# Kernel tuning notes

Measured on AMD Instinct MI355X. Metric: run time of the kernel, lower is better.

The kernel has to match this reference:

```python
"""One inference step of a 4-layer hybrid decoder trunk (RWKV-7 time mixing || chunked causal gMLP spatial gating).

Each layer: h -> RMSNorm -> ONE combined input projection whose columns are partitioned into
  RWKV-7 branch : r, k, v (D_R each), decay low-rank down (R_W), in-context-rate low-rank down (R_A)
                  [these columns pass through a learned width-2 token shift], SiLU gate (D_R)
  SGU branch    : u, v (D_G each), SiLU gate (D_G)
  merge gates   : gate_a, gate_b (D_MODEL each)
RWKV-7 branch: wkv7 per-token recurrence S_t = S_{t-1}(diag(w_t) - kk_t (kk_t*a_t)^T) + v_t k_t^T, y_t = S_t r_t,
  per-head group norm + bonus term, times SiLU gate, projected to D_MODEL.
SGU branch: u * (W_s LN(v) + b) with W_s a lower-triangular 128x128 position-mixing matrix per channel group
  applied inside 128-aligned chunks, times SiLU gate, projected to D_MODEL.
Merge: sigmoid(gate_a)*A + sigmoid(gate_b)*B, then one output projection, residual add. Final RMSNorm.

Inputs:
  x_prompt    (BATCH, SEQ, D_MODEL)      new sequences, positions 0..SEQ-1
  x_sample    (DEC_BATCH, DEC_SEQ, D_MODEL) new tokens at positions PAST_LEN..PAST_LEN+DEC_SEQ-1
  state_wkv   (DEPTH, DEC_BATCH, H_R, HEAD, HEAD)  RWKV-7 matrix state (value x key) per layer
  state_shift (DEPTH, DEC_BATCH, 1, D_SHIFT)       last pre-shift row of the token-shifted projection columns
  + weights (stacked over DEPTH).
Output tuple:
  y_prompt          (BATCH, SEQ, D_MODEL)
  y_sample          (DEC_BATCH, DEC_SEQ, D_MODEL)
  new_wkv_prompt    (DEPTH, BATCH, H_R, HEAD, HEAD)
  new_shift_prompt  (DEPTH, BATCH, 1, D_SHIFT)
  new_wkv_sample    (DEPTH, DEC_BATCH, H_R, HEAD, HEAD)
  new_shift_sample  (DEPTH, DEC_BATCH, 1, D_SHIFT)
  new_chunk_v_sample(DEPTH, DEC_BATCH, DEC_SEQ, D_G)  normalised SGU v rows of the new chunk
"""
import jax, jax.numpy as jnp
from jax import lax

D_MODEL = 2048
BATCH = 4
SEQ = 2048
DEPTH = 4
DEC_BATCH = 128
DEC_SEQ = 8

HEAD = 64
D_R = D_MODEL // 2
H_R = D_R // HEAD
R_W = 64
R_A = 64
D_SHIFT = 3 * D_R + R_W + R_A
CHUNK = 128
D_G = D_MODEL // 2
N_GROUPS = 8
GW = D_G // N_GROUPS
N_IN = D_SHIFT + D_R + 3 * D_G + 2 * D_MODEL
RMS_EPS = 1e-6
LN_EPS = 1e-5
GN_EPS = 64e-5


def rms_norm(x, g):
    xf = x.astype(jnp.float32)
    y = xf * lax.rsqrt(jnp.mean(xf * xf, axis=-1, keepdims=True) + RMS_EPS)
    return (y * g).astype(x.dtype)


def layer_norm(x, g, b):
    xf = x.astype(jnp.float32)
    mu = jnp.mean(xf, axis=-1, keepdims=True)
    var = jnp.mean(jnp.square(xf - mu), axis=-1, keepdims=True)
    return ((xf - mu) * lax.rsqrt(var + LN_EPS) * g + b).astype(x.dtype)


def wkv7_scan(S0, r, w, k, v, a, b):
    """Per-token RWKV-7 recurrence. r,w,k,v,a,b: (B,T,H,HEAD) f32; S0: (B,H,HEAD_v,HEAD_k)."""
    def step(S, inp):
        r_t, w_t, k_t, v_t, a_t, b_t = inp
        Sa = jnp.einsum('bhvk,bhk->bhv', S, a_t)
        S = S * w_t[:, :, None, :] + Sa[..., None] * b_t[:, :, None, :] + v_t[..., None] * k_t[:, :, None, :]
        y = jnp.einsum('bhvk,bhk->bhv', S, r_t)
        return S, y
    xs = tuple(jnp.swapaxes(t, 0, 1) for t in (r, w, k, v, a, b))
    S, ys = lax.scan(step, S0, xs)
    return S, jnp.swapaxes(ys, 0, 1)


def chunk_spatial_mix(vn, sgu_w, sgu_b):
    """Causal chunked position mixing. vn: (B,T,D_G); chunks of CHUNK start at multiples of CHUNK.
    T is either a multiple of CHUNK (prompt) or < CHUNK (first rows of a new chunk, sample)."""
    Bn, T, _ = vn.shape
    L = CHUNK if T % CHUNK == 0 else T
    C = T // L
    vr = vn.reshape(Bn, C, L, N_GROUPS, GW)
    mask = jnp.tril(jnp.ones((L, L), vn.dtype))
    Wm = sgu_w[:, :L, :L] * mask
    s = jnp.einsum('gts,bcsgd->bctgd', Wm, vr) + jnp.transpose(sgu_b[:, :L])[None, None, :, :, None]
    return s.reshape(Bn, T, D_G)


def mixer_layer(h, shift_prev, S0, norm_g, w_in, shift_mu, w0, w2, a0, a2, k_k, k_a, r_k,
                lnx_g, lnx_b, sgu_ln_g, sgu_ln_b, sgu_w, sgu_b, w_proj_a, w_proj_b, w_out):
    Bn, T, _ = h.shape
    xn = rms_norm(h, norm_g)
    z = xn @ w_in
    zs = z[..., :D_SHIFT]
    zs_prev = jnp.concatenate([shift_prev.astype(z.dtype), zs[:, :-1]], axis=1)
    zs_mix = zs + (zs_prev - zs) * shift_mu
    new_shift = zs[:, -1:]
    r, k, v, wd, ad = jnp.split(zs_mix, [D_R, 2 * D_R, 3 * D_R, 3 * D_R + R_W], axis=-1)
    g_r, u, vg, g_g, gate_a, gate_b = jnp.split(
        z[..., D_SHIFT:], [D_R, D_R + D_G, D_R + 2 * D_G, D_R + 3 * D_G, D_R + 3 * D_G + D_MODEL], axis=-1)

    f32 = jnp.float32
    r, k, v, wd, ad = (t.astype(f32) for t in (r, k, v, wd, ad))
    w_log = -jax.nn.softplus(-(w0 + jnp.tanh(wd) @ w2)) - 0.5
    decay = jnp.exp(-jnp.exp(w_log))
    a_gate = jax.nn.sigmoid(a0 + ad @ a2)
    kk = (k * k_k).reshape(Bn, T, H_R, HEAD)
    kk = kk / jnp.maximum(jnp.linalg.norm(kk, axis=-1, keepdims=True), 1e-12)
    k = k * (1.0 + (a_gate - 1.0) * k_a)
    hs = lambda t: t.reshape(Bn, T, H_R, HEAD)
    rh, kh, vh, ah = hs(r), hs(k), hs(v), hs(a_gate)
    S, y = wkv7_scan(S0.astype(f32), rh, hs(decay), kh, vh, -kk, kk * ah)
    mu = jnp.mean(y, axis=-1, keepdims=True)
    var = jnp.mean(jnp.square(y - mu), axis=-1, keepdims=True)
    y = (y - mu) * lax.rsqrt(var + GN_EPS) * lnx_g.reshape(H_R, HEAD) + lnx_b.reshape(H_R, HEAD)
    y = y + jnp.sum(rh * kh * r_k, axis=-1, keepdims=True) * vh
    y = y.reshape(Bn, T, D_R).astype(h.dtype)
    ya = (y * jax.nn.silu(g_r)) @ w_proj_a

    vn = layer_norm(vg, sgu_ln_g, sgu_ln_b)
    s = chunk_spatial_mix(vn, sgu_w, sgu_b)
    yb = (u * s * jax.nn.silu(g_g)) @ w_proj_b

    m = jax.nn.sigmoid(gate_a) * ya + jax.nn.sigmoid(gate_b) * yb
    return h + m @ w_out, new_shift, S, vn


def setup_inputs(seed: int = 0) -> dict:
    key = jax.random.key(seed)
    ks = jax.random.split(key, 32)
    nrm = lambda k, shape, s: jax.random.normal(k, shape, jnp.float32) * s
    return {
        "x_prompt": nrm(ks[0], (BATCH, SEQ, D_MODEL), 1.0),
        "x_sample": nrm(ks[1], (DEC_BATCH, DEC_SEQ, D_MODEL), 1.0),
        "state_wkv": nrm(ks[2], (DEPTH, DEC_BATCH, H_R, HEAD, HEAD), 0.3),
        "state_shift": nrm(ks[3], (DEPTH, DEC_BATCH, 1, D_SHIFT), 1.0),
        "norm_g": 1.0 + nrm(ks[4], (DEPTH, D_MODEL), 0.05),
        "w_in": nrm(ks[5], (DEPTH, D_MODEL, N_IN), D_MODEL ** -0.5),
        "shift_mu": jax.random.uniform(ks[6], (DEPTH, D_SHIFT), jnp.float32, 0.1, 0.9),
        "w0": nrm(ks[7], (DEPTH, D_R), 0.5),
        "w2": nrm(ks[8], (DEPTH, R_W, D_R), 0.5 * R_W ** -0.5),
        "a0": nrm(ks[9], (DEPTH, D_R), 0.1),
        "a2": nrm(ks[10], (DEPTH, R_A, D_R), R_A ** -0.5),
        "k_k": 0.85 + nrm(ks[11], (DEPTH, D_R), 0.05),
        "k_a": 1.0 + nrm(ks[12], (DEPTH, D_R), 0.05),
        "r_k": nrm(ks[13], (DEPTH, H_R, HEAD), 0.1),
        "lnx_g": 1.0 + nrm(ks[14], (DEPTH, D_R), 0.05),
        "lnx_b": nrm(ks[15], (DEPTH, D_R), 0.02),
        "sgu_ln_g": 1.0 + nrm(ks[16], (DEPTH, D_G), 0.05),
        "sgu_ln_b": nrm(ks[17], (DEPTH, D_G), 0.02),
        "sgu_w": nrm(ks[18], (DEPTH, N_GROUPS, CHUNK, CHUNK), CHUNK ** -0.5),
        "sgu_b": 1.0 + nrm(ks[19], (DEPTH, N_GROUPS, CHUNK), 0.1),
        "w_proj_a": nrm(ks[20], (DEPTH, D_R, D_MODEL), D_R ** -0.5),
        "w_proj_b": nrm(ks[21], (DEPTH, D_G, D_MODEL), D_G ** -0.5),
        "w_out": nrm(ks[22], (DEPTH, D_MODEL, D_MODEL), D_MODEL ** -0.5),
        "final_norm_g": 1.0 + nrm(ks[23], (D_MODEL,), 0.05),
    }


def reference(x_prompt, x_sample, state_wkv, state_shift, norm_g, w_in, shift_mu, w0, w2, a0, a2,
              k_k, k_a, r_k, lnx_g, lnx_b, sgu_ln_g, sgu_ln_b, sgu_w, sgu_b, w_proj_a, w_proj_b,
              w_out, final_norm_g):
    hp, hs = x_prompt, x_sample
    wkv_p, shift_p, wkv_s, shift_s, chunk_v_s = [], [], [], [], []
    shift0 = jnp.zeros((BATCH, 1, D_SHIFT), x_prompt.dtype)
    S0 = jnp.zeros((BATCH, H_R, HEAD, HEAD), jnp.float32)
    for l in range(DEPTH):
        lp = (norm_g[l], w_in[l], shift_mu[l], w0[l], w2[l], a0[l], a2[l], k_k[l], k_a[l], r_k[l],
              lnx_g[l], lnx_b[l], sgu_ln_g[l], sgu_ln_b[l], sgu_w[l], sgu_b[l],
              w_proj_a[l], w_proj_b[l], w_out[l])
        hp, sh_p, S_p, _ = mixer_layer(hp, shift0, S0, *lp)
        hs, sh_s, S_s, vn_s = mixer_layer(hs, state_shift[l], state_wkv[l], *lp)
        wkv_p.append(S_p)
        shift_p.append(sh_p)
        wkv_s.append(S_s.astype(state_wkv.dtype))
        shift_s.append(sh_s.astype(state_shift.dtype))
        chunk_v_s.append(vn_s)
    y_prompt = rms_norm(hp, final_norm_g)
    y_sample = rms_norm(hs, final_norm_g)
    return (y_prompt, y_sample, jnp.stack(wkv_p), jnp.stack(shift_p), jnp.stack(wkv_s),
            jnp.stack(shift_s), jnp.stack(chunk_v_s))
```

## Files before the change

### kernel.hip

```cpp
#include <hip/hip_runtime.h>
#include <hip/hip_cooperative_groups.h>
#include <cstdio>
namespace cg = cooperative_groups;

#ifndef MK_SINGLE
#define MK_SINGLE 1
#endif

#define LAS __attribute__((address_space(3)))
typedef unsigned short bf16_t;
typedef short bf16x8 __attribute__((ext_vector_type(8)));
typedef float f32x4 __attribute__((ext_vector_type(4)));
typedef float f32x2 __attribute__((ext_vector_type(2)));
typedef unsigned u32x4 __attribute__((ext_vector_type(4)));
typedef unsigned u32x2 __attribute__((ext_vector_type(2)));

constexpr int DM = 2048, DEPTH = 4;
constexpr int MP = 8192, MS = 1024, MT = 9216;
constexpr int DSH = 3200;
constexpr int NP = 11520;
constexpr int NIN = 11392;
constexpr int C_R = 0, C_K = 1024, C_V = 2048, C_WD = 3072, C_AD = 3136, C_GR = 3200, C_U = 4224, C_VG = 5248, C_GG = 6272, C_GA = 7296, C_GB = 9344;
constexpr size_t O_YP = 0, O_WKVP = 18874368, O_SHP = 19922944, O_WKVS = 19974144, O_SHS = 53528576, O_CV = 55166976;
constexpr int NPHASE = 1 + 7 * DEPTH;

constexpr int XCD_BAR_WORDS_C = 3456;
struct Params { const float* in[24]; float* out; char* ws; };
constexpr size_t al256(size_t x) { return (x + 255) & ~(size_t)255; }
constexpr size_t WS_WINT = 0;
constexpr size_t WS_PABT = WS_WINT + al256((size_t)DEPTH * NP * DM * 2);
constexpr size_t WS_WOT = WS_PABT + al256((size_t)DEPTH * DM * DM * 2);
constexpr size_t WS_XN = WS_WOT + al256((size_t)DEPTH * DM * DM * 2);
constexpr size_t WS_Z = WS_XN + al256((size_t)MT * DM * 2);
constexpr size_t WS_VNT = WS_Z + al256((size_t)MT * NP * 2);
constexpr size_t WS_VNTS = WS_VNT + al256((size_t)64 * 1024 * 128 * 2);
constexpr size_t WS_YAB = WS_VNTS + al256((size_t)128 * 1024 * 8 * 2);
constexpr size_t WS_M = WS_YAB + al256((size_t)MT * DM * 2);
constexpr size_t WS_H = WS_M + al256((size_t)MT * DM * 2);
constexpr size_t WS_REC = WS_H + al256((size_t)MT * DM * 4);
constexpr int RECF = 256;
constexpr size_t WS_YBUF = WS_REC + al256((size_t)MT * 16 * RECF * 4);
constexpr size_t WS_W2T = WS_YBUF + al256((size_t)MT * 1024 * 4);
constexpr size_t WS_A2T = WS_W2T + al256((size_t)DEPTH * 1024 * 64 * 2);
constexpr size_t WS_BAR = WS_A2T + al256((size_t)DEPTH * 1024 * 64 * 2);
constexpr size_t WS_END = WS_BAR + al256((size_t)XCD_BAR_WORDS_C * 4);
#define P_X_PROMPT (p.in[0])
#define P_X_SAMPLE (p.in[1])
#define P_STATE_WKV (p.in[2])
#define P_STATE_SHIFT (p.in[3])
#define P_NORM_G (p.in[4])
#define P_W_IN (p.in[5])
#define P_SHIFT_MU (p.in[6])
#define P_W0 (p.in[7])
#define P_W2 (p.in[8])
#define P_A0 (p.in[9])
#define P_A2 (p.in[10])
#define P_K_K (p.in[11])
#define P_K_A (p.in[12])
#define P_R_K (p.in[13])
#define P_LNX_G (p.in[14])
#define P_LNX_B (p.in[15])
#define P_SGU_LN_G (p.in[16])
#define P_SGU_LN_B (p.in[17])
#define P_SGU_W (p.in[18])
#define P_SGU_B (p.in[19])
#define P_W_PROJ_A (p.in[20])
#define P_W_PROJ_B (p.in[21])
#define P_W_OUT (p.in[22])
#define P_FINAL_G (p.in[23])
#define P_WINT ((bf16_t*)(p.ws + WS_WINT))
#define P_PABT ((bf16_t*)(p.ws + WS_PABT))
#define P_WOT ((bf16_t*)(p.ws + WS_WOT))
#define P_XN ((bf16_t*)(p.ws + WS_XN))
#define P_Z ((bf16_t*)(p.ws + WS_Z))
#define P_VNT ((bf16_t*)(p.ws + WS_VNT))
#define P_VNTS ((bf16_t*)(p.ws + WS_VNTS))
#define P_YAB ((bf16_t*)(p.ws + WS_YAB))
#define P_M ((bf16_t*)(p.ws + WS_M))
#define P_H ((float*)(p.ws + WS_H))
#define P_REC ((float*)(p.ws + WS_REC))
#define P_YBUF ((float*)(p.ws + WS_YBUF))
#define P_W2T ((bf16_t*)(p.ws + WS_W2T))
#define P_A2T ((bf16_t*)(p.ws + WS_A2T))

extern __shared__ __attribute__((aligned(16))) unsigned char smem_raw[];

__device__ __forceinline__ int otid() { int t = threadIdx.x; asm volatile("" : "+v"(t)); return t; }
__device__ __forceinline__ float bf2f(bf16_t v) { return __uint_as_float(((unsigned)v) << 16); }
__device__ __forceinline__ float bflo(unsigned v) { return __uint_as_float(v << 16); }
__device__ __forceinline__ float bfhi(unsigned v) { return __uint_as_float(v & 0xffff0000u); }
__device__ __forceinline__ unsigned pk_bf16(float lo, float hi) { unsigned r; asm("v_cvt_pk_bf16_f32 %0, %1, %2" : "=v"(r) : "v"(lo), "v"(hi)); return r; }
template <int CTRL> __device__ __forceinline__ float dppf(float x) { return __int_as_float(__builtin_amdgcn_update_dpp(0, __float_as_int(x), CTRL, 0xF, 0xF, true)); }
__device__ __forceinline__ float red16(float x) { x += dppf<0xB1>(x); x += dppf<0x4E>(x); x += dppf<0x141>(x); x += dppf<0x140>(x); return x; }
__device__ __forceinline__ void red16x2(float& x, float& y) { x += dppf<0xB1>(x); y += dppf<0xB1>(y); x += dppf<0x4E>(x); y += dppf<0x4E>(y); x += dppf<0x141>(x); y += dppf<0x141>(y); x += dppf<0x140>(x); y += dppf<0x140>(y); }
__device__ __forceinline__ float red32(float x) { x = red16(x); x += __shfl_xor(x, 16); return x; }
__device__ __forceinline__ float red64(float x) { x = red16(x); x += __shfl_xor(x, 16); x += __shfl_xor(x, 32); return x; }
__device__ __forceinline__ float sigmoidf_(float x) { return __builtin_amdgcn_rcpf(1.f + __expf(-x)); }
__device__ __forceinline__ float tanhf_(float x) { const float e = __expf(2.f * fminf(fmaxf(x, -15.f), 15.f)); return 1.f - 2.f * __builtin_amdgcn_rcpf(1.f + e); }
__device__ __forceinline__ float siluf_(float x) { return x * __builtin_amdgcn_rcpf(1.f + __expf(-x)); }

namespace pg8 {
constexpr int BM = 256, BK = 64, HALF = 128, HTB = HALF * BK * 2, STAGE_BYTES = 8 * HTB, NXCD = 8, WGM = 8;
__device__ __forceinline__ int lds_byte(int r, int c) { const int st = (r >> 4) * 2 + (c >> 5), rr = r & 15, cc = c & 31, ob = rr * 64 + cc * 2; return st * 1024 + (ob ^ (((ob >> 9) & 1) << 5)); }
__device__ __forceinline__ void stage_rc(int b, int& R, int& C) { const int st = b / 1024, sb = b % 1024, swz = sb ^ (((sb >> 9) & 1) << 5); R = (st >> 1) * 16 + swz / 64; C = (st & 1) * 32 + (swz % 64) / 2; }
__device__ __forceinline__ int perm32(int rho) { const int n = rho >> 4, i = rho & 15; return 8 * (i >> 2) + 4 * n + (i & 3); }
struct Unit { int pm, pn, seg; };
struct Gemm { const bf16_t* A; const bf16_t* Bt; int M, N, K; };
struct StaticOrder {
    int nM, nN, nwg, G, c;
    __device__ void init(int M, int N, int G_, int c_, int split_ = 0) { nM = M / BM; nN = N / BM; nwg = nM * nN; G = G_; c = c_; split = split_; }
    int split;
    __device__ bool next(int i, Unit& u) const {
        u.seg = split ? (i & 1) : 0; if (split) i >>= 1;
        const long L = (long)i * G + c; if (L >= nwg) return false;
        int wgid = (int)L; { const int q = nwg / NXCD, r = nwg % NXCD, xcd = wgid % NXCD, off = wgid / NXCD; wgid = (xcd < r ? xcd * (q + 1) : r * (q + 1) + (xcd - r) * q) + off; }
        const int nig = WGM * nN, gid = wgid / nig, fm = gid * WGM, gsz = (nM - fm) < WGM ? (nM - fm) : WGM;
        u.pm = fm + ((wgid % nig) % gsz); u.pn = (wgid % nig) / gsz; return true;
    }
};

template <class Epi, class Sched>
__device__ __forceinline__ void gemm_phase(LAS unsigned char* lds, const Gemm g, const Sched& S, const Epi& E) {
    const int tid = otid(), wid = __builtin_amdgcn_readfirstlane(tid >> 6), lane = tid & 63, wr = wid >> 2, wc = wid & 3, fr = lane & 15, fq = lane >> 4;
    const int ld = g.K, nt = Epi::SPLIT2 ? g.K / BK / 2 : g.K / BK;
    const size_t segstep = (size_t)nt * BK * 2;
    unsigned voffA[2], voffB[2];
#pragma unroll
    for (int i = 0; i < 2; ++i) { int R, C; stage_rc(tid * 16 + i * 8192, R, C); const int Rb = Epi::PERM ? ((R & ~31) + perm32(R & 31)) : R;
        voffA[i] = (unsigned)(R * ld + C) * 2u; voffB[i] = (unsigned)(Rb * ld + C) * 2u; }
    const size_t kstep = (size_t)(BK * 2);
    const size_t hstep = (size_t)HALF * ld * 2;
    const size_t tstep = 2 * hstep;
    const unsigned ldsw = (unsigned)wid * 1024u;
    const int aoff = lds_byte(wr * 64 + fr, fq * 8), boff = lds_byte(wc * 32 + fr, fq * 8);
#define PG8_SA(b, h) (((b) * 2 + (h)) * HTB)
#define PG8_SB(b, h) ((4 + (b) * 2 + (h)) * HTB)
#define PG8_STAGE(bufoff, gbase, voff) do { _Pragma("unroll") for (int _i = 0; _i < 2; ++_i) \
        __builtin_amdgcn_global_load_lds((const unsigned*)((const char*)(gbase) + (voff)[_i]), (LAS unsigned*)(lds + (bufoff) + ldsw + _i * 8192), 16, 0, 0); } while (0)
#define PG8_LDA(dst, b, h) do { _Pragma("unroll") for (int m = 0; m < 4; ++m) _Pragma("unroll") for (int k = 0; k < 2; ++k) dst[m][k] = *(const LAS bf16x8*)(lds + PG8_SA(b, h) + aoff + m * 2048 + k * 1024); } while (0)
#define PG8_LDB(dst, b, h) do { _Pragma("unroll") for (int n = 0; n < 2; ++n) _Pragma("unroll") for (int k = 0; k < 2; ++k) dst[n][k] = *(const LAS bf16x8*)(lds + PG8_SB(b, h) + boff + n * 2048 + k * 1024); } while (0)
#define PG8_MMA(ai, bj, At, Bt) do { __builtin_amdgcn_s_setprio(1); _Pragma("unroll") for (int m = 0; m < 4; ++m) _Pragma("unroll") for (int n = 0; n < 2; ++n) _Pragma("unroll") for (int k = 0; k < 2; ++k) \
        acc[ai][bj][m][n] = __builtin_amdgcn_mfma_f32_16x16x32_bf16(Bt[n][k], At[m][k], acc[ai][bj][m][n], 0, 0, 0); __builtin_amdgcn_s_setprio(0); } while (0)
#define PG8_WAIT_V(n) asm volatile("s_waitcnt vmcnt(" #n ")" ::: "memory")
#define PG8_WAIT_L(n) asm volatile("s_waitcnt lgkmcnt(" #n ")" ::: "memory")
#define PG8_BAR __builtin_amdgcn_s_barrier()
#define PG8_SCHED __builtin_amdgcn_sched_barrier(0)
    Unit cur, nxt; int ui = 0;
    if (!S.next(0, cur)) return;
    f32x4 acc[2][2][4][2];
#pragma unroll
    for (int a = 0; a < 2; ++a)
#pragma unroll
        for (int b = 0; b < 2; ++b)
#pragma unroll
            for (int m = 0; m < 4; ++m)
#pragma unroll
                for (int n = 0; n < 2; ++n) acc[a][b][m][n] = (f32x4){0.f, 0.f, 0.f, 0.f};
    bf16x8 At[4][2], B0[2][2], B1[2][2];
    const char* cA = (const char*)g.A + (size_t)cur.pm * tstep + (Epi::SPLIT2 ? cur.seg * segstep : 0); const char* cB = (const char*)g.Bt + (size_t)cur.pn * tstep + (Epi::SPLIT2 ? cur.seg * segstep : 0);
    PG8_STAGE(PG8_SB(0, 0), cB, voffB); PG8_STAGE(PG8_SA(0, 0), cA, voffA); PG8_STAGE(PG8_SB(0, 1), cB + hstep, voffB); PG8_STAGE(PG8_SA(0, 1), cA + hstep, voffA);
    if (wr == 1) PG8_BAR;
    PG8_WAIT_V(4); PG8_BAR;
    PG8_STAGE(PG8_SB(1, 0), cB + kstep, voffB); PG8_STAGE(PG8_SA(1, 0), cA + kstep, voffA); PG8_STAGE(PG8_SB(1, 1), cB + hstep + kstep, voffB);
    PG8_WAIT_V(6); PG8_BAR;
    for (;;) {
        const bool has_next = S.next(ui + 1, nxt);
        const char* nA = has_next ? (const char*)g.A + (size_t)nxt.pm * tstep + (Epi::SPLIT2 ? nxt.seg * segstep : 0) : cA; const char* nB = has_next ? (const char*)g.Bt + (size_t)nxt.pn * tstep + (Epi::SPLIT2 ? nxt.seg * segstep : 0) : cB;
        for (int t = 0; t < nt; t += 2) {
            const bool last = (t == nt - 2);
            const char* a1 = cA + (size_t)(t + 1) * kstep;
            const char* a2 = last ? nA : cA + (size_t)(t + 2) * kstep; const char* b2 = last ? nB : cB + (size_t)(t + 2) * kstep;
            const char* a3 = a2 + kstep; const char* b3 = b2 + kstep;
            PG8_LDB(B0, 0, 0); PG8_SCHED; PG8_LDA(At, 0, 0); PG8_STAGE(PG8_SA(1, 1), a1 + hstep, voffA);
            PG8_WAIT_L(8); PG8_BAR; PG8_WAIT_L(0); PG8_MMA(0, 0, At, B0); PG8_BAR; PG8_SCHED;
            PG8_LDB(B1, 0, 1); PG8_STAGE(PG8_SB(0, 0), b2, voffB);
            PG8_BAR; PG8_WAIT_L(0); PG8_MMA(0, 1, At, B1); PG8_BAR;
            PG8_LDA(At, 0, 1); PG8_STAGE(PG8_SA(0, 0), a2, voffA);
            PG8_BAR; PG8_WAIT_L(0); PG8_MMA(1, 0, At, B0); PG8_BAR; PG8_SCHED;
            PG8_STAGE(PG8_SB(0, 1), b2 + hstep, voffB);
            PG8_WAIT_V(6); PG8_BAR; PG8_MMA(1, 1, At, B1); PG8_BAR;
            PG8_LDB(B0, 1, 0); PG8_SCHED; PG8_LDA(At, 1, 0); PG8_STAGE(PG8_SA(0, 1), a2 + hstep, voffA);
            PG8_WAIT_L(8); PG8_BAR; PG8_WAIT_L(0); PG8_MMA(0, 0, At, B0); PG8_BAR; PG8_SCHED;
            PG8_LDB(B1, 1, 1); PG8_STAGE(PG8_SB(1, 0), b3, voffB);
            PG8_BAR; PG8_WAIT_L(0); PG8_MMA(0, 1, At, B1); PG8_BAR;
            PG8_LDA(At, 1, 1); PG8_STAGE(PG8_SA(1, 0), a3, voffA);
            PG8_BAR; PG8_WAIT_L(0); PG8_MMA(1, 0, At, B0); PG8_BAR; PG8_SCHED;
            PG8_STAGE(PG8_SB(1, 1), b3 + hstep, voffB);
            PG8_WAIT_V(6); PG8_BAR; PG8_MMA(1, 1, At, B1); PG8_BAR;
        }
        E(acc, cur, wr, wc, fr, fq);
        if (!has_next) break;
        if (!(Epi::SPLIT2 && cur.seg == 0))
#pragma unroll
        for (int a = 0; a < 2; ++a)
#pragma unroll
            for (int b = 0; b < 2; ++b)
#pragma unroll
                for (int m = 0; m < 4; ++m)
#pragma unroll
                    for (int n = 0; n < 2; ++n) acc[a][b][m][n] = (f32x4){0.f, 0.f, 0.f, 0.f};
        cur = nxt; cA = nA; cB = nB; ++ui;
    }
    PG8_WAIT_V(0);
    if (wr == 0) PG8_BAR;
    PG8_BAR;
#undef PG8_SA
#undef PG8_SB
#undef PG8_STAGE
#undef PG8_LDA
#undef PG8_LDB
#undef PG8_MMA
#undef PG8_WAIT_V
#undef PG8_WAIT_L
#undef PG8_BAR
#undef PG8_SCHED
}
}

struct EpiZ {
    static constexpr bool PERM = true, SPLIT2 = false;
    bf16_t* Z;
    __device__ __forceinline__ void operator()(f32x4 (&acc)[2][2][4][2], const pg8::Unit& u, int wr, int wc, int fr, int fq) const {
        const int row0 = u.pm * 256 + wr * 64 + fr, col0 = u.pn * 256 + wc * 32 + 8 * fq;
#pragma unroll
        for (int ai = 0; ai < 2; ++ai)
#pragma unroll
            for (int m = 0; m < 4; ++m) { bf16_t* rowp = Z + (size_t)(row0 + ai * 128 + m * 16) * NP + col0;
#pragma unroll
                for (int bj = 0; bj < 2; ++bj) { const f32x4 v0 = acc[ai][bj][m][0], v1 = acc[ai][bj][m][1];
                    u32x4 o; o[0] = pk_bf16(v0[0], v0[1]); o[1] = pk_bf16(v0[2], v0[3]); o[2] = pk_bf16(v1[0], v1[1]); o[3] = pk_bf16(v1[2], v1[3]);
                    *(u32x4*)(rowp + bj * 128) = o; } }
    }
};
struct EpiMerge {
    static constexpr bool PERM = true, SPLIT2 = true;
    const bf16_t* Z; bf16_t* Mo;
    __device__ __forceinline__ void mid(f32x4 (&acc)[2][2][4][2], const pg8::Unit& u, int wr, int wc, int fr, int fq) const {
        const int row0 = u.pm * 256 + wr * 64 + fr, col0 = u.pn * 256 + wc * 32 + 8 * fq;
#pragma unroll
        for (int ai = 0; ai < 2; ++ai)
#pragma unroll
            for (int m = 0; m < 4; ++m) { const bf16_t* zr = Z + (size_t)(row0 + ai * 128 + m * 16) * NP + col0;
#pragma unroll
                for (int bj = 0; bj < 2; ++bj) { const u32x4 ga = *(const u32x4*)(zr + C_GA + bj * 128), gb = *(const u32x4*)(zr + C_GB + bj * 128);
#pragma unroll
                    for (int q = 0; q < 4; ++q) { const float a0 = bflo(ga[q]), a1 = bfhi(ga[q]), b0 = bflo(gb[q]), b1 = bfhi(gb[q]);
                        const float r0 = (1.f + __expf(-b0)) * __builtin_amdgcn_rcpf(1.f + __expf(-a0)), r1 = (1.f + __expf(-b1)) * __builtin_amdgcn_rcpf(1.f + __expf(-a1));
                        acc[ai][bj][m][q >> 1][(q & 1) * 2] *= r0; acc[ai][bj][m][q >> 1][(q & 1) * 2 + 1] *= r1; } } }
    }
    __device__ __forceinline__ void fin(f32x4 (&acc)[2][2][4][2], const pg8::Unit& u, int wr, int wc, int fr, int fq) const {
        const int row0 = u.pm * 256 + wr * 64 + fr, col0 = u.pn * 256 + wc * 32 + 8 * fq;
#pragma unroll
        for (int ai = 0; ai < 2; ++ai)
#pragma unroll
            for (int m = 0; m < 4; ++m) { const size_t r = (size_t)(row0 + ai * 128 + m * 16); const bf16_t* zr = Z + r * NP + col0; bf16_t* mo = Mo + r * DM + col0;
#pragma unroll
                for (int bj = 0; bj < 2; ++bj) { const u32x4 gb = *(const u32x4*)(zr + C_GB + bj * 128); u32x4 o;
#pragma unroll
                    for (int q = 0; q < 4; ++q) { const float s0 = sigmoidf_(bflo(gb[q])), s1 = sigmoidf_(bfhi(gb[q]));
                        o[q] = pk_bf16(acc[ai][bj][m][q >> 1][(q & 1) * 2] * s0, acc[ai][bj][m][q >> 1][(q & 1) * 2 + 1] * s1); }
                    *(u32x4*)(mo + bj * 128) = o; } }
    }
    __device__ __forceinline__ void operator()(f32x4 (&acc)[2][2][4][2], const pg8::Unit& u, int wr, int wc, int fr, int fq) const {
        if (u.seg == 0) mid(acc, u, wr, wc, fr, fq); else fin(acc, u, wr, wc, fr, fq);
    }
};
struct EpiOut {
    static constexpr bool PERM = false, SPLIT2 = false;
    const float* hp; const float* hs; float* Ho;
    __device__ __forceinline__ void operator()(f32x4 (&acc)[2][2][4][2], const pg8::Unit& u, int wr, int wc, int fr, int fq) const {
        const int row0 = u.pm * 256 + wr * 64 + fr, col0 = u.pn * 256 + wc * 32 + 4 * fq;
        const float* src = (u.pm < 32) ? hp + (size_t)row0 * DM : hs + (size_t)(row0 - MP) * DM;
#pragma unroll
        for (int ai = 0; ai < 2; ++ai)
#pragma unroll
            for (int m = 0; m < 4; ++m) { const size_t ro = (size_t)(ai * 128 + m * 16) * DM + col0; float* dst = Ho + (size_t)row0 * DM + ro;
#pragma unroll
                for (int bj = 0; bj < 2; ++bj)
#pragma unroll
                    for (int n = 0; n < 2; ++n) { const f32x4 o = *(const f32x4*)(src + ro + bj * 128 + n * 16) + acc[ai][bj][m][n]; *(f32x4*)(dst + bj * 128 + n * 16) = o; } }
    }
};

__device__ __forceinline__ void conv_unit(const float* __restrict__ W, int K, int N, int Npad, bf16_t* __restrict__ Wt, int ldt, int unit, int lane) {
    const int nnb = Npad >> 6; const int kb = unit / nnb, nb = unit - kb * nnb;
    const int n = nb * 64 + lane, k0 = kb * 64;
    bf16_t* dst = Wt + (size_t)n * ldt + k0;
    if (n < N) {
        const float* src = W + (size_t)k0 * N + n;
        float v[64];
#pragma unroll
        for (int j = 0; j < 64; ++j) v[j] = src[(size_t)j * N];
#pragma unroll
        for (int kk = 0; kk < 64; kk += 8) { u32x4 o; o[0] = pk_bf16(v[kk], v[kk + 1]); o[1] = pk_bf16(v[kk + 2], v[kk + 3]); o[2] = pk_bf16(v[kk + 4], v[kk + 5]); o[3] = pk_bf16(v[kk + 6], v[kk + 7]);
            *(u32x4*)(dst + kk) = o; }
    } else {
#pragma unroll
        for (int kk = 0; kk < 64; kk += 8) *(u32x4*)(dst + kk) = (u32x4){0u, 0u, 0u, 0u};
    }
}
__device__ void phase_convert(const Params& p, int l, int gw, int nw) {
    const int lane = otid() & 63;
    constexpr int U_IN = (NP / 64) * 32, U_P = 32 * 16, U_O = 32 * 32, U_L = U_IN + 2 * U_P + U_O;
    for (int u = gw; u < U_L; u += nw) {
        int r = u;
        if (r < U_IN) conv_unit(P_W_IN + (size_t)l * DM * NIN, DM, NIN, NP, P_WINT + (size_t)l * NP * DM, DM, r, lane);
        else if ((r -= U_IN) < U_P) conv_unit(P_W_PROJ_A + (size_t)l * 1024 * DM, 1024, DM, DM, P_PABT + (size_t)l * DM * DM, DM, r, lane);
        else if ((r -= U_P) < U_P) conv_unit(P_W_PROJ_B + (size_t)l * 1024 * DM, 1024, DM, DM, P_PABT + (size_t)l * DM * DM + 1024, DM, r, lane);
        else { r -= U_P; conv_unit(P_W_OUT + (size_t)l * DM * DM, DM, DM, DM, P_WOT + (size_t)l * DM * DM, DM, r, lane); }
    }
}

__device__ void phase_rmsnorm(const float* hp, const float* hs, const float* g, bf16_t* obf, float* of32) {
    const int lane = otid() & 63, gw = blockIdx.x * 8 + (otid() >> 6), nw = gridDim.x * 8;
    for (int row = gw; row < MT; row += nw) {
        const f32x4* x = (const f32x4*)(row < MP ? hp + (size_t)row * DM : hs + (size_t)(row - MP) * DM);
        f32x4 v[8]; float ss = 0.f;
#pragma unroll
        for (int i = 0; i < 8; ++i) { v[i] = x[lane + 64 * i]; ss += v[i][0] * v[i][0] + v[i][1] * v[i][1] + v[i][2] * v[i][2] + v[i][3] * v[i][3]; }
        ss = red64(ss);
        const float rstd = rsqrtf(ss * (1.f / DM) + 1e-6f);
#pragma unroll
        for (int i = 0; i < 8; ++i) { const f32x4 gg = ((const f32x4*)g)[lane + 64 * i]; const f32x4 o = v[i] * rstd * gg;
            if (obf) { u32x2 w; w[0] = pk_bf16(o[0], o[1]); w[1] = pk_bf16(o[2], o[3]); *(u32x2*)(obf + (size_t)row * DM + (lane + 64 * i) * 4) = w; }
            else *(f32x4*)(of32 + (size_t)row * DM + (lane + 64 * i) * 4) = o; }
    }
}

__device__ void phase_prep(const Params& p, int l) {
    LAS float* sm = (LAS float*)smem_raw;
    LAS bf16_t* twb = (LAS bf16_t*)sm;
    LAS bf16_t* adb = twb + 16 * 72;
    LAS float* red = sm + 1152;
    LAS float* lwla = sm + 2048;
    const int tid = otid(), lane = tid & 63, wv = tid >> 6;
    const int c = tid * 2;
    const float* mu = P_SHIFT_MU + l * DSH;
    for (int i = tid; i < 2 * 8 * 72 / 2; i += 512) { const int m_ = i / 288, r_ = i % 288; ((LAS unsigned*)(twb + m_ * 16 * 72 + 8 * 72))[r_] = 0u; }
    for (int item = blockIdx.x; item < MT / 8; item += gridDim.x) {
        const int row0 = item * 8;
        const bool samp = row0 >= MP;
        const int sb = (row0 - MP) >> 3, pb = row0 >> 11, t0 = row0 & 2047;
        const bf16_t* zr = P_Z + (size_t)row0 * NP;
        const float* sprev = P_STATE_SHIFT + (size_t)(l * 128 + (samp ? sb : 0)) * DSH;
        const bool zprev = (!samp) && (t0 == 0);
        {
            const int j = tid & 127, col = C_WD + j, tp = tid >> 7;
            const float m_ = mu[col];
#pragma unroll
            for (int tt = 0; tt < 2; ++tt) { const int t = tp * 2 + tt;
                const float cur = bf2f(zr[(size_t)t * NP + col]);
                float prv;
                if (t == 0) prv = samp ? sprev[col] : (zprev ? 0.f : bf2f(*(zr + col - NP))); else prv = bf2f(zr[(size_t)(t - 1) * NP + col]);
                const float mix = cur + (prv - cur) * m_;
                if (j < 64) twb[t * 72 + j] = (bf16_t)(pk_bf16(tanhf_(mix), 0.f) & 0xffffu); else adb[t * 72 + j - 64] = (bf16_t)(pk_bf16(mix, 0.f) & 0xffffu); }
        }
        unsigned vgw[8];
#pragma unroll
        for (int t = 0; t < 8; ++t) vgw[t] = *(const unsigned*)(zr + (size_t)t * NP + C_VG + c);
        float rm[8][2], km[8][2], vm[8][2];
#pragma unroll
        for (int sec = 0; sec < 3; ++sec) { const int col = sec * 1024 + c;
            float p0, p1;
            if (samp) { const f32x2 s2 = *(const f32x2*)(sprev + col); p0 = s2[0]; p1 = s2[1]; }
            else if (zprev) { p0 = 0.f; p1 = 0.f; }
            else { const unsigned w = *(const unsigned*)(zr + col - NP); p0 = bflo(w); p1 = bfhi(w); }
            const f32x2 m2 = *(const f32x2*)(mu + col);
#pragma unroll
            for (int t = 0; t < 8; ++t) { const unsigned w = *(const unsigned*)(zr + (size_t)t * NP + col); const float c0 = bflo(w), c1 = bfhi(w);
                const float x0 = c0 + (p0 - c0) * m2[0], x1 = c1 + (p1 - c1) * m2[1];
                if (sec == 0) { rm[t][0] = x0; rm[t][1] = x1; } else if (sec == 1) { km[t][0] = x0; km[t][1] = x1; } else { vm[t][0] = x0; vm[t][1] = x1; }
                p0 = c0; p1 = c1; } }
        __syncthreads();
        {
            const int fr = lane & 15, fq = lane >> 4;
            bf16x8 aw[2], aa[2];
#pragma unroll
            for (int ks = 0; ks < 2; ++ks) { aw[ks] = *(const LAS bf16x8*)(twb + fr * 72 + ks * 32 + fq * 8); aa[ks] = *(const LAS bf16x8*)(adb + fr * 72 + ks * 32 + fq * 8); }
            const bf16_t* w2t = P_W2T + ((size_t)l * 1024 + wv * 128 + fr) * 64 + fq * 8;
            const bf16_t* a2t = P_A2T + ((size_t)l * 1024 + wv * 128 + fr) * 64 + fq * 8;
#pragma unroll
            for (int nt = 0; nt < 8; ++nt) {
                f32x4 dw = (f32x4){0.f, 0.f, 0.f, 0.f}, da = (f32x4){0.f, 0.f, 0.f, 0.f};
#pragma unroll
                for (int ks = 0; ks < 2; ++ks) { const bf16x8 bw = *(const bf16x8*)(w2t + nt * 16 * 64 + ks * 32), ba = *(const bf16x8*)(a2t + nt * 16 * 64 + ks * 32);
                    dw = __builtin_amdgcn_mfma_f32_16x16x32_bf16(aw[ks], bw, dw, 0, 0, 0); da = __builtin_amdgcn_mfma_f32_16x16x32_bf16(aa[ks], ba, da, 0, 0, 0); }
                if (fq < 2) { const int ch = wv * 128 + nt * 16 + fr;
#pragma unroll
                    for (int r = 0; r < 4; ++r) *(LAS f32x2*)(lwla + ((fq * 4 + r) * 1024 + ch) * 2) = (f32x2){dw[r], da[r]}; }
            }
        }
        __syncthreads();
        float lw[8][2], la[8][2];
        { const f32x2 w0v = *(const f32x2*)(P_W0 + l * 1024 + c), a0v = *(const f32x2*)(P_A0 + l * 1024 + c);
#pragma unroll
          for (int t = 0; t < 8; ++t) { const f32x4 v = *(const LAS f32x4*)(lwla + (t * 1024 + c) * 2);
              lw[t][0] = w0v[0] + v[0]; la[t][0] = a0v[0] + v[1]; lw[t][1] = w0v[1] + v[2]; la[t][1] = a0v[1] + v[3]; } }
        {
            const f32x2 kkv = *(const f32x2*)(P_K_K + l * 1024 + c), kav = *(const f32x2*)(P_K_A + l * 1024 + c);
            const int hh = c >> 6, cc = c & 63;
#pragma unroll
            for (int t = 0; t < 8; ++t) {
// ... 223 lines not shown
        const f32x4 r4 = (f32x4){bflo(p0[0]), bfhi(p0[0]), bflo(p1[0]), bfhi(p1[0])}, k4 = (f32x4){bflo(p0[1]), bfhi(p0[1]), bflo(p1[1]), bfhi(p1[1])}, v4 = (f32x4){va[0], va[1], vb[0], vb[1]};
        const f32x4 rk = *(const f32x4*)(P_R_K + (size_t)l * 1024 + ch);
        const float mean = red16(y[0] + y[1] + y[2] + y[3]) * (1.f / 64.f);
        const f32x4 d = y - mean;
        const float var = red16(dot4(d, d)) * (1.f / 64.f);
        const float rs = rsqrtf(var + 64e-5f);
        const float srk = red16(r4[0] * k4[0] * rk[0] + r4[1] * k4[1] * rk[1] + r4[2] * k4[2] * rk[2] + r4[3] * k4[3] * rk[3]);
        const f32x4 lg = *(const f32x4*)(P_LNX_G + (size_t)l * 1024 + ch), lb = *(const f32x4*)(P_LNX_B + (size_t)l * 1024 + ch);
        const u32x2 gr = *(const u32x2*)(P_Z + (size_t)row * NP + C_GR + ch);
        const f32x4 yo = d * rs * lg + lb + srk * v4;
        u32x2 o; o[0] = pk_bf16(yo[0] * siluf_(bflo(gr[0])), yo[1] * siluf_(bfhi(gr[0]))); o[1] = pk_bf16(yo[2] * siluf_(bflo(gr[1])), yo[3] * siluf_(bfhi(gr[1])));
        *(u32x2*)(P_YAB + (size_t)row * DM + ch) = o;
    }
}


#define XB_TMO      128
#define XB_XCNT(j)  (256  + 64 * (j))
#define XB_XSUB(j)  (1280 + 64 * (j))
#define XB_XGEN(j)  (2304 + 64 * (j))
#define XB_TOP      3328
#define XB_TOPGEN   3392
#define XCD_BAR_WORDS 3456
#define XB_SPIN_CAP (1u << 20)
__device__ __forceinline__ unsigned xb_ld(unsigned* p)              { return __hip_atomic_load(p, __ATOMIC_RELAXED, __HIP_MEMORY_SCOPE_AGENT); }
__device__ __forceinline__ unsigned xb_add(unsigned* p, unsigned v) { return __hip_atomic_fetch_add(p, v, __ATOMIC_RELAXED, __HIP_MEMORY_SCOPE_AGENT); }
__device__ __forceinline__ unsigned xb_xcc_id() { return (unsigned)__builtin_amdgcn_s_getreg((3 << 11) | 20) & 0xFu; }
#define XB_SPIN(cond, bar) do { unsigned _sp = 0; while (cond) { __builtin_amdgcn_s_sleep(1); \
    if ((++_sp & 255u) == 0u) { if (xb_ld(&(bar)[XB_TMO])) break; if (_sp > XB_SPIN_CAP) { atomicAdd(&(bar)[XB_TMO], 1u); break; } } } } while (0)
struct XcdBarrier { unsigned* bar; unsigned x; volatile LAS unsigned* st; };
__device__ __forceinline__ XcdBarrier xcd_barrier_post(unsigned* bar, volatile LAS unsigned* st) {
    XcdBarrier b; b.bar = bar; b.x = xb_xcc_id(); b.st = st;
    if (threadIdx.x == 0) (void)xb_add(&bar[XB_XCNT(b.x)], 1u);
    return b;
}
__device__ __forceinline__ void xcd_barrier_complete(unsigned* bar, unsigned x, unsigned& nloc, unsigned& nx) {
    const unsigned G = gridDim.x * gridDim.y * gridDim.z;
    unsigned sum, cnt, mine, sp = 0u;
    for (;;) {
        sum = 0u; cnt = 0u; mine = 0u;
#pragma unroll
        for (unsigned j = 0; j < 16; ++j) { const unsigned c = xb_ld(&bar[XB_XCNT(j)]); sum += c; cnt += (c > 0u) ? 1u : 0u; mine = (j == x) ? c : mine; }
        if (sum == G) break;
        __builtin_amdgcn_s_sleep(1);
        if ((++sp & 255u) == 0u) { if (xb_ld(&bar[XB_TMO])) break; if (sp > XB_SPIN_CAP) { atomicAdd(&bar[XB_TMO], 1u); break; } }
    }
    nloc = mine > 0u ? mine : 1u; nx = cnt > 0u ? cnt : 1u;
}
__device__ __forceinline__ void xcd_barrier(const XcdBarrier& b) {
    asm volatile("s_waitcnt vmcnt(0)" ::: "memory");
    __syncthreads();
    if (threadIdx.x == 0) {
        unsigned* bar = b.bar;
        __builtin_amdgcn_s_waitcnt(0);
        unsigned nloc = b.st[0], nx = b.st[1];
        if (nloc == 0u) { xcd_barrier_complete(bar, b.x, nloc, nx); b.st[0] = nloc; b.st[1] = nx; }
        const unsigned old = xb_add(&bar[XB_XSUB(b.x)], 1u);
        const unsigned gen = old / nloc;
        if (old + 1u == (gen + 1u) * nloc) {
            __builtin_amdgcn_fence(__ATOMIC_RELEASE, "agent");
            asm volatile("s_waitcnt vmcnt(0)" ::: "memory");
            const unsigned og = xb_add(&bar[XB_TOP], 1u);
            const unsigned tg = og / nx;
            if (og + 1u == (tg + 1u) * nx) xb_add(&bar[XB_TOPGEN], 1u);
            else XB_SPIN(xb_ld(&bar[XB_TOPGEN]) == tg, bar);
            __builtin_amdgcn_fence(__ATOMIC_ACQUIRE, "agent");
            xb_add(&bar[XB_XGEN(b.x)], 1u);
            asm volatile("s_waitcnt vmcnt(0)" ::: "memory");
        } else {
            XB_SPIN(xb_ld(&bar[XB_XGEN(b.x)]) == gen, bar);
            __builtin_amdgcn_fence(__ATOMIC_ACQUIRE, "agent");
            asm volatile("s_waitcnt vmcnt(0)" ::: "memory");
        }
    }
    __syncthreads();
}

template <int ST> __device__ __forceinline__ void run_stage(const Params& p, int l) {
    LAS unsigned char* lds = (LAS unsigned char*)smem_raw;
    pg8::StaticOrder S;
    if (ST == 7) { { const int gw = blockIdx.x * 8 + (otid() >> 6), lane = otid() & 63;
                     if (gw < 128) { const int l2 = gw >> 5, m2 = (gw >> 4) & 1, u2 = gw & 15;
                         conv_unit((m2 ? P_A2 : P_W2) + (size_t)l2 * 64 * 1024, 64, 1024, 1024, (m2 ? P_A2T : P_W2T) + (size_t)l2 * 1024 * 64, 64, u2, lane); } }
                   phase_convert(p, 0, blockIdx.x * 8 + (otid() >> 6), gridDim.x * 8); phase_rmsnorm(P_X_PROMPT, P_X_SAMPLE, P_NORM_G, P_XN, nullptr); }
    if (ST == 0) { pg8::Gemm g{P_XN, P_WINT + (size_t)l * NP * DM, MT, NP, DM}; S.init(MT, NP, gridDim.x, blockIdx.x); EpiZ e{P_Z}; pg8::gemm_phase(lds, g, S, e); }
    if (ST == 1) phase_prep(p, l);
    if (ST == 2) phase_scan(p, l);
    if (ST == 3) phase_post(p, l);
    if (ST == 4) { pg8::Gemm g{P_YAB, P_PABT + (size_t)l * DM * DM, MT, DM, DM}; S.init(MT, DM, gridDim.x, blockIdx.x, 1); EpiMerge e{P_Z, P_M}; pg8::gemm_phase(lds, g, S, e); }
    if (ST == 5) { pg8::Gemm g{P_M, P_WOT + (size_t)l * DM * DM, MT, DM, DM}; S.init(MT, DM, gridDim.x, blockIdx.x);
                   EpiOut e{l == 0 ? P_X_PROMPT : P_H, l == 0 ? P_X_SAMPLE : P_H + (size_t)MP * DM, P_H}; pg8::gemm_phase(lds, g, S, e); }
    if (ST == 6) { if (l < DEPTH - 1) phase_rmsnorm(P_H, P_H + (size_t)MP * DM, P_NORM_G + (size_t)(l + 1) * DM, P_XN, nullptr);
                   else phase_rmsnorm(P_H, P_H + (size_t)MP * DM, P_FINAL_G, nullptr, p.out + O_YP); }
}

#if MK_SINGLE
#ifndef REP0
#define REP0 1
#endif
#ifndef REP1
#define REP1 1
#endif
#ifndef REP2
#define REP2 1
#endif
#ifndef REP3
#define REP3 1
#endif
#ifndef REP4
#define REP4 1
#endif
#ifndef REP6
#define REP6 1
#endif
#ifndef REP7
#define REP7 1
#endif
__global__ void __launch_bounds__(512, 2) mega(Params p) {
    cg::grid_group grid = cg::this_grid();
    __shared__ uint4 xb_words;
    if (threadIdx.x == 0) xb_words = make_uint4(0u, 0u, 0u, 0u);
    __syncthreads();
    const XcdBarrier xb = xcd_barrier_post((unsigned*)(p.ws + WS_BAR), (volatile LAS unsigned*)&xb_words);
#define GSYNC() xcd_barrier(xb)
    for (int r = 0; r < REP7; ++r) { run_stage<7>(p, 0); grid.sync(); }
    for (int l = 0; l < DEPTH; ++l) {
        for (int r = 0; r < REP0; ++r) { run_stage<0>(p, l); GSYNC(); }
        for (int r = 0; r < REP1; ++r) { run_stage<1>(p, l); GSYNC(); }
        for (int r = 0; r < REP2; ++r) { run_stage<2>(p, l); GSYNC(); }
        for (int r = 0; r < REP3; ++r) { run_stage<3>(p, l); GSYNC(); }
        for (int r = 0; r < REP4; ++r) { run_stage<4>(p, l); GSYNC(); }
        run_stage<5>(p, l); GSYNC();
        for (int r = 0; r < REP6; ++r) { run_stage<6>(p, l); if (l + 1 < DEPTH || r + 1 < REP6) GSYNC(); }
    }
}
#else
template <int ST> __global__ void __launch_bounds__(512, 2) stage_k(Params p, int l) { run_stage<ST>(p, l); }
#endif

template <class K> static void set_lds(K k, size_t bytes) { (void)hipFuncSetAttribute((const void*)k, hipFuncAttributeMaxDynamicSharedMemorySize, (int)bytes); }

extern "C" void kernel_launch(void* const* d_in, const int* in_sizes, int n_in, void* d_out, int out_size, void* d_ws, size_t ws_size, hipStream_t stream) {
    constexpr size_t kDynLds = 131072;
    static int grid_blocks = 0;
    if (!grid_blocks) {
        int dev = 0, cus = 0;
        (void)hipGetDevice(&dev);
        (void)hipDeviceGetAttribute(&cus, hipDeviceAttributeMultiprocessorCount, dev);
#if MK_SINGLE
        int per_cu = 0;
        set_lds(mega, kDynLds);
        (void)hipOccupancyMaxActiveBlocksPerMultiprocessor(&per_cu, mega, 512, kDynLds);
        if (per_cu < 1) fprintf(stderr, "occupancy query returned %d\n", per_cu);
#else
        set_lds(stage_k<0>, kDynLds); set_lds(stage_k<1>, kDynLds); set_lds(stage_k<2>, kDynLds); set_lds(stage_k<3>, kDynLds);
        set_lds(stage_k<4>, kDynLds); set_lds(stage_k<5>, kDynLds); set_lds(stage_k<6>, kDynLds); set_lds(stage_k<7>, kDynLds);
#endif
        grid_blocks = cus > 0 ? cus : 256;
    }
    Params p{};
    for (int i = 0; i < 24; ++i) p.in[i] = (const float*)d_in[i];
    p.out = (float*)d_out; p.ws = (char*)d_ws;
    if (ws_size < WS_END) fprintf(stderr, "workspace too small: %zu < %zu\n", ws_size, (size_t)WS_END);
#if MK_SINGLE
    (void)hipMemsetAsync(p.ws + WS_BAR, 0, (size_t)XCD_BAR_WORDS_C * 4, stream);
    void* args[] = {&p};
    hipError_t e = hipLaunchCooperativeKernel((void*)mega, dim3(grid_blocks), dim3(512), args, kDynLds, stream);
    if (e != hipSuccess) fprintf(stderr, "cooperative launch failed: %s (grid %d)\n", hipGetErrorString(e), grid_blocks);
#else
    const dim3 G(grid_blocks), B(512);
    hipLaunchKernelGGL(stage_k<7>, G, B, kDynLds, stream, p, 0);
    for (int l = 0; l < DEPTH; ++l) {
        hipLaunchKernelGGL(stage_k<0>, G, B, kDynLds, stream, p, l);
        hipLaunchKernelGGL(stage_k<1>, G, B, kDynLds, stream, p, l);
        hipLaunchKernelGGL(stage_k<2>, G, B, kDynLds, stream, p, l);
        hipLaunchKernelGGL(stage_k<3>, G, B, kDynLds, stream, p, l);
// ... 7 lines not shown
```

Baseline: 4.902 ms.

## Split-K the decode-row tail of the output projection GEMM

After: 4.825 ms. About the same (-1.6%).

```diff
diff --git a/kernel.hip b/kernel.hip
--- a/kernel.hip
+++ b/kernel.hip
@@ -40,7 +40,8 @@
 constexpr size_t WS_REC = WS_H + al256((size_t)MT * DM * 4);
 constexpr int RECF = 256;
 constexpr size_t WS_YBUF = WS_REC + al256((size_t)MT * 16 * RECF * 4);
-constexpr size_t WS_W2T = WS_YBUF + al256((size_t)MT * 1024 * 4);
+constexpr size_t WS_PART = WS_YBUF + al256((size_t)MT * 1024 * 4);
+constexpr size_t WS_W2T = WS_PART + al256((size_t)2 * MS * DM * 4);
 constexpr size_t WS_A2T = WS_W2T + al256((size_t)DEPTH * 1024 * 64 * 2);
 constexpr size_t WS_BAR = WS_A2T + al256((size_t)DEPTH * 1024 * 64 * 2);
 constexpr size_t WS_END = WS_BAR + al256((size_t)XCD_BAR_WORDS_C * 4);
@@ -80,6 +81,7 @@
 #define P_H ((float*)(p.ws + WS_H))
 #define P_REC ((float*)(p.ws + WS_REC))
 #define P_YBUF ((float*)(p.ws + WS_YBUF))
+#define P_PART ((float*)(p.ws + WS_PART))
 #define P_W2T ((bf16_t*)(p.ws + WS_W2T))
 #define P_A2T ((bf16_t*)(p.ws + WS_A2T))
 
@@ -100,18 +102,29 @@
 __device__ __forceinline__ float siluf_(float x) { return x * __builtin_amdgcn_rcpf(1.f + __expf(-x)); }
 
 namespace pg8 {
+constexpr int TAILK = 2;
 constexpr int BM = 256, BK = 64, HALF = 128, HTB = HALF * BK * 2, STAGE_BYTES = 8 * HTB, NXCD = 8, WGM = 8;
 __device__ __forceinline__ int lds_byte(int r, int c) { const int st = (r >> 4) * 2 + (c >> 5), rr = r & 15, cc = c & 31, ob = rr * 64 + cc * 2; return st * 1024 + (ob ^ (((ob >> 9) & 1) << 5)); }
 __device__ __forceinline__ void stage_rc(int b, int& R, int& C) { const int st = b / 1024, sb = b % 1024, swz = sb ^ (((sb >> 9) & 1) << 5); R = (st >> 1) * 16 + swz / 64; C = (st & 1) * 32 + (swz % 64) / 2; }
 __device__ __forceinline__ int perm32(int rho) { const int n = rho >> 4, i = rho & 15; return 8 * (i >> 2) + 4 * n + (i & 3); }
-struct Unit { int pm, pn, seg; };
+struct Unit { int pm, pn, seg, nt, kofs; };
 struct Gemm { const bf16_t* A; const bf16_t* Bt; int M, N, K; };
 struct StaticOrder {
     int nM, nN, nwg, G, c;
-    __device__ void init(int M, int N, int G_, int c_, int split_ = 0) { nM = M / BM; nN = N / BM; nwg = nM * nN; G = G_; c = c_; split = split_; }
-    int split;
+    __device__ void init(int M, int N, int K, int G_, int c_, int split_ = 0, int tail_pm0_ = 0) { nM = M / BM; nN = N / BM; nwg = nM * nN; G = G_; c = c_; split = split_; ntk = K / BK; tail_pm0 = tail_pm0_; }
+    int split, ntk;
+    int tail_pm0;
     __device__ bool next(int i, Unit& u) const {
+        if (tail_pm0 > 0) {
+            const int nmain = tail_pm0 * nN; const long L = (long)i * G + c;
+            if (L >= nmain) { const long sidx = L - nmain; if (sidx >= (long)(nM - tail_pm0) * nN * TAILK) return false;
+                const int tt = (int)(sidx / TAILK), sl = (int)(sidx % TAILK); u.pm = tail_pm0 + tt / nN; u.pn = tt % nN; u.seg = 1 + sl; u.nt = ntk / TAILK; u.kofs = sl * (ntk / TAILK); return true; }
+            int wgid = (int)L; { const int q = nmain / NXCD, r = nmain % NXCD, xcd = wgid % NXCD, off = wgid / NXCD; wgid = (xcd < r ? xcd * (q + 1) : r * (q + 1) + (xcd - r) * q) + off; }
+            const int nig = WGM * nN, gid = wgid / nig, fm = gid * WGM, gsz = (tail_pm0 - fm) < WGM ? (tail_pm0 - fm) : WGM;
+            u.pm = fm + ((wgid % nig) % gsz); u.pn = (wgid % nig) / gsz; u.seg = 0; u.nt = ntk; u.kofs = 0; return true;
+        }
         u.seg = split ? (i & 1) : 0; if (split) i >>= 1;
+        u.nt = split ? ntk / 2 : ntk; u.kofs = u.seg * u.nt;
         const long L = (long)i * G + c; if (L >= nwg) return false;
         int wgid = (int)L; { const int q = nwg / NXCD, r = nwg % NXCD, xcd = wgid % NXCD, off = wgid / NXCD; wgid = (xcd < r ? xcd * (q + 1) : r * (q + 1) + (xcd - r) * q) + off; }
         const int nig = WGM * nN, gid = wgid / nig, fm = gid * WGM, gsz = (nM - fm) < WGM ? (nM - fm) : WGM;
@@ -122,8 +135,7 @@
 template <class Epi, class Sched>
 __device__ __forceinline__ void gemm_phase(LAS unsigned char* lds, const Gemm g, const Sched& S, const Epi& E) {
     const int tid = otid(), wid = __builtin_amdgcn_readfirstlane(tid >> 6), lane = tid & 63, wr = wid >> 2, wc = wid & 3, fr = lane & 15, fq = lane >> 4;
-    const int ld = g.K, nt = Epi::SPLIT2 ? g.K / BK / 2 : g.K / BK;
-    const size_t segstep = (size_t)nt * BK * 2;
+    const int ld = g.K;
     unsigned voffA[2], voffB[2];
 #pragma unroll
     for (int i = 0; i < 2; ++i) { int R, C; stage_rc(tid * 16 + i * 8192, R, C); const int Rb = Epi::PERM ? ((R & ~31) + perm32(R & 31)) : R;
@@ -157,7 +169,7 @@
 #pragma unroll
                 for (int n = 0; n < 2; ++n) acc[a][b][m][n] = (f32x4){0.f, 0.f, 0.f, 0.f};
     bf16x8 At[4][2], B0[2][2], B1[2][2];
-    const char* cA = (const char*)g.A + (size_t)cur.pm * tstep + (Epi::SPLIT2 ? cur.seg * segstep : 0); const char* cB = (const char*)g.Bt + (size_t)cur.pn * tstep + (Epi::SPLIT2 ? cur.seg * segstep : 0);
+    const char* cA = (const char*)g.A + (size_t)cur.pm * tstep + (size_t)cur.kofs * kstep; const char* cB = (const char*)g.Bt + (size_t)cur.pn * tstep + (size_t)cur.kofs * kstep;
     PG8_STAGE(PG8_SB(0, 0), cB, voffB); PG8_STAGE(PG8_SA(0, 0), cA, voffA); PG8_STAGE(PG8_SB(0, 1), cB + hstep, voffB); PG8_STAGE(PG8_SA(0, 1), cA + hstep, voffA);
     if (wr == 1) PG8_BAR;
     PG8_WAIT_V(4); PG8_BAR;
@@ -165,7 +177,8 @@
     PG8_WAIT_V(6); PG8_BAR;
     for (;;) {
         const bool has_next = S.next(ui + 1, nxt);
-        const char* nA = has_next ? (const char*)g.A + (size_t)nxt.pm * tstep + (Epi::SPLIT2 ? nxt.seg * segstep : 0) : cA; const char* nB = has_next ? (const char*)g.Bt + (size_t)nxt.pn * tstep + (Epi::SPLIT2 ? nxt.seg * segstep : 0) : cB;
+        const char* nA = has_next ? (const char*)g.A + (size_t)nxt.pm * tstep + (size_t)nxt.kofs * kstep : cA; const char* nB = has_next ? (const char*)g.Bt + (size_t)nxt.pn * tstep + (size_t)nxt.kofs * kstep : cB;
+        const int nt = cur.nt;
         for (int t = 0; t < nt; t += 2) {
             const bool last = (t == nt - 2);
             const char* a1 = cA + (size_t)(t + 1) * kstep;
@@ -267,9 +280,21 @@
 };
 struct EpiOut {
     static constexpr bool PERM = false, SPLIT2 = false;
-    const float* hp; const float* hs; float* Ho;
+    const float* hp; const float* hs; float* Ho; float* Part;
     __device__ __forceinline__ void operator()(f32x4 (&acc)[2][2][4][2], const pg8::Unit& u, int wr, int wc, int fr, int fq) const {
         const int row0 = u.pm * 256 + wr * 64 + fr, col0 = u.pn * 256 + wc * 32 + 4 * fq;
+        if (u.seg) {
+            float* pb = Part + ((size_t)(u.seg - 1) * MS + (row0 - MP)) * DM + col0;
+#pragma unroll
+            for (int ai = 0; ai < 2; ++ai)
+#pragma unroll
+                for (int m = 0; m < 4; ++m)
+#pragma unroll
+                    for (int bj = 0; bj < 2; ++bj)
+#pragma unroll
+                        for (int n = 0; n < 2; ++n) *(f32x4*)(pb + (size_t)(ai * 128 + m * 16) * DM + bj * 128 + n * 16) = acc[ai][bj][m][n];
+            return;
+        }
         const float* src = (u.pm < 32) ? hp + (size_t)row0 * DM : hs + (size_t)(row0 - MP) * DM;
 #pragma unroll
         for (int ai = 0; ai < 2; ++ai)
@@ -311,13 +336,23 @@
     }
 }
 
-__device__ void phase_rmsnorm(const float* hp, const float* hs, const float* g, bf16_t* obf, float* of32) {
+__device__ void phase_rmsnorm(const float* hp, const float* hs, const float* g, bf16_t* obf, float* of32, const float* part, float* hs_w) {
     const int lane = otid() & 63, gw = blockIdx.x * 8 + (otid() >> 6), nw = gridDim.x * 8;
     for (int row = gw; row < MT; row += nw) {
         const f32x4* x = (const f32x4*)(row < MP ? hp + (size_t)row * DM : hs + (size_t)(row - MP) * DM);
         f32x4 v[8]; float ss = 0.f;
 #pragma unroll
-        for (int i = 0; i < 8; ++i) { v[i] = x[lane + 64 * i]; ss += v[i][0] * v[i][0] + v[i][1] * v[i][1] + v[i][2] * v[i][2] + v[i][3] * v[i][3]; }
+        for (int i = 0; i < 8; ++i) v[i] = x[lane + 64 * i];
+        if (part && row >= MP) {
+#pragma unroll
+            for (int sl = 0; sl < pg8::TAILK; ++sl) { const f32x4* pp = (const f32x4*)(part + ((size_t)sl * MS + (row - MP)) * DM);
+#pragma unroll
+                for (int i = 0; i < 8; ++i) v[i] += pp[lane + 64 * i]; }
+#pragma unroll
+            for (int i = 0; i < 8; ++i) ((f32x4*)(hs_w + (size_t)(row - MP) * DM))[lane + 64 * i] = v[i];
+        }
+#pragma unroll
+        for (int i = 0; i < 8; ++i) ss += v[i][0] * v[i][0] + v[i][1] * v[i][1] + v[i][2] * v[i][2] + v[i][3] * v[i][3];
         ss = red64(ss);
         const float rstd = rsqrtf(ss * (1.f / DM) + 1e-6f);
 #pragma unroll
@@ -707,16 +742,18 @@
     if (ST == 7) { { const int gw = blockIdx.x * 8 + (otid() >> 6), lane = otid() & 63;
                      if (gw < 128) { const int l2 = gw >> 5, m2 = (gw >> 4) & 1, u2 = gw & 15;
                          conv_unit((m2 ? P_A2 : P_W2) + (size_t)l2 * 64 * 1024, 64, 1024, 1024, (m2 ? P_A2T : P_W2T) + (size_t)l2 * 1024 * 64, 64, u2, lane); } }
-                   phase_convert(p, 0, blockIdx.x * 8 + (otid() >> 6), gridDim.x * 8); phase_rmsnorm(P_X_PROMPT, P_X_SAMPLE, P_NORM_G, P_XN, nullptr); }
-    if (ST == 0) { pg8::Gemm g{P_XN, P_WINT + (size_t)l * NP * DM, MT, NP, DM}; S.init(MT, NP, gridDim.x, blockIdx.x); EpiZ e{P_Z}; pg8::gemm_phase(lds, g, S, e); }
+                   { const f32x4* xs = (const f32x4*)P_X_SAMPLE; f32x4* hd = (f32x4*)(P_H + (size_t)MP * DM);
+                     for (int i = blockIdx.x * 512 + otid(); i < MS * DM / 4; i += gridDim.x * 512) hd[i] = xs[i]; }
+                   phase_convert(p, 0, blockIdx.x * 8 + (otid() >> 6), gridDim.x * 8); phase_rmsnorm(P_X_PROMPT, P_X_SAMPLE, P_NORM_G, P_XN, nullptr, nullptr, nullptr); }
+    if (ST == 0) { pg8::Gemm g{P_XN, P_WINT + (size_t)l * NP * DM, MT, NP, DM}; S.init(MT, NP, DM, gridDim.x, blockIdx.x); EpiZ e{P_Z}; pg8::gemm_phase(lds, g, S, e); }
     if (ST == 1) phase_prep(p, l);
     if (ST == 2) phase_scan(p, l);
     if (ST == 3) phase_post(p, l);
-    if (ST == 4) { pg8::Gemm g{P_YAB, P_PABT + (size_t)l * DM * DM, MT, DM, DM}; S.init(MT, DM, gridDim.x, blockIdx.x, 1); EpiMerge e{P_Z, P_M}; pg8::gemm_phase(lds, g, S, e); }
-    if (ST == 5) { pg8::Gemm g{P_M, P_WOT + (size_t)l * DM * DM, MT, DM, DM}; S.init(MT, DM, gridDim.x, blockIdx.x);
-                   EpiOut e{l == 0 ? P_X_PROMPT : P_H, l == 0 ? P_X_SAMPLE : P_H + (size_t)MP * DM, P_H}; pg8::gemm_phase(lds, g, S, e); }
-    if (ST == 6) { if (l < DEPTH - 1) phase_rmsnorm(P_H, P_H + (size_t)MP * DM, P_NORM_G + (size_t)(l + 1) * DM, P_XN, nullptr);
-                   else phase_rmsnorm(P_H, P_H + (size_t)MP * DM, P_FINAL_G, nullptr, p.out + O_YP); }
+    if (ST == 4) { pg8::Gemm g{P_YAB, P_PABT + (size_t)l * DM * DM, MT, DM, DM}; S.init(MT, DM, DM, gridDim.x, blockIdx.x, 1); EpiMerge e{P_Z, P_M}; pg8::gemm_phase(lds, g, S, e); }
+    if (ST == 5) { pg8::Gemm g{P_M, P_WOT + (size_t)l * DM * DM, MT, DM, DM}; S.init(MT, DM, DM, gridDim.x, blockIdx.x, 0, MP / 256);
+                   EpiOut e{l == 0 ? P_X_PROMPT : P_H, P_H + (size_t)MP * DM, P_H, P_PART}; pg8::gemm_phase(lds, g, S, e); }
+    if (ST == 6) { if (l < DEPTH - 1) phase_rmsnorm(P_H, P_H + (size_t)MP * DM, P_NORM_G + (size_t)(l + 1) * DM, P_XN, nullptr, P_PART, P_H + (size_t)MP * DM);
+                   else phase_rmsnorm(P_H, P_H + (size_t)MP * DM, P_FINAL_G, nullptr, p.out + O_YP, P_PART, P_H + (size_t)MP * DM); }
 }
 
 #if MK_SINGLE
```
